# Optimization experiments

Measured on AMD Instinct MI355X. Metric: run time of the kernel, lower is better.

Reference implementation:

```python
import math
import jax, jax.numpy as jnp
from jax import lax

D_MODEL = 1024
BATCH = 4
SEQ = 4096
DEPTH = 4

GRID_W = 64
CTX_LEN = 256
N_MIXERS = 4
Q_BLOCK = 128
NORM_EPS = 1e-6
NEG_INF = -1e30
ROPE_BASE = 10000.0
ROPE_DIM = 64

MLA_HEADS = 8
MLA_Q_RANK = 384
MLA_KV_RANK = 256
MLA_NOPE = 128
MLA_ROPE = ROPE_DIM
MLA_V = 128
MLA_WIDTH = MLA_HEADS * MLA_V

HY_WIDTH = D_MODEL
HY_ORDER = 2
HY_SHORT = 3
HY_EMB = 33
HY_BANDS = (HY_EMB - 1) // 2
HY_FILT_HIDDEN = 64
HY_DECAY_TARGET = 1e-2
HY_FAST_DECAY = 0.3
HY_SLOW_DECAY = 1.5

SWA_Q_HEADS = 16
SWA_KV_HEADS = 4
SWA_GROUP = SWA_Q_HEADS // SWA_KV_HEADS
SWA_HEAD_DIM = ROPE_DIM
SWA_WINDOW = 128
SWA_WIDTH = SWA_Q_HEADS * SWA_HEAD_DIM

CF_WIDTH = D_MODEL
CF_KERNEL = 31


def n_layers_of(m):
    return len(range(m, DEPTH, N_MIXERS))


def rmsnorm(x, g):
    xf = x.astype(jnp.float32)
    y = xf * lax.rsqrt(jnp.mean(xf * xf, axis=-1, keepdims=True) + NORM_EPS)
    return (y * g.astype(jnp.float32)).astype(x.dtype)


def layernorm(x, g, b):
    xf = x.astype(jnp.float32)
    mu = jnp.mean(xf, axis=-1, keepdims=True)
    xc = xf - mu
    var = jnp.mean(xc * xc, axis=-1, keepdims=True)
    return (xc * lax.rsqrt(var + NORM_EPS) * g.astype(jnp.float32) + b.astype(jnp.float32)).astype(x.dtype)


def modulate(h, shift, scale):
    return h * (1 + scale) + shift


def grid_rope(L, dim, dtype):
    rows = L // GRID_W
    row = jnp.repeat(jnp.arange(rows, dtype=jnp.float32), GRID_W)
    col = jnp.tile(jnp.arange(GRID_W, dtype=jnp.float32), rows)
    n_freq = dim // 4
    inv = ROPE_BASE ** (-jnp.arange(n_freq, dtype=jnp.float32) / n_freq)
    ang = jnp.concatenate([row[:, None] * inv, col[:, None] * inv], axis=-1)
    return jnp.cos(ang).astype(dtype), jnp.sin(ang).astype(dtype)


def apply_rope(x, cos, sin):
    half = x.shape[-1] // 2
    x1, x2 = x[..., :half], x[..., half:]
    return jnp.concatenate([x1 * cos - x2 * sin, x1 * sin + x2 * cos], axis=-1)


def depthwise_conv(u, w, b):
    K, C = w.shape
    pad = (K - 1) // 2
    y = lax.conv_general_dilated(u, w[:, None, :].astype(u.dtype), window_strides=(1,),
                                 padding=[(pad, pad)], dimension_numbers=('NWC', 'WIO', 'NWC'),
                                 feature_group_count=C)
    return y + b


def to_blocks(t):
    B, L = t.shape[:2]
    return jnp.moveaxis(t.reshape(B, L // Q_BLOCK, Q_BLOCK, *t.shape[2:]), 1, 0)


def from_blocks(o):
    nb, B, Q = o.shape[:3]
    return jnp.moveaxis(o, 0, 1).reshape(B, nb * Q, *o.shape[3:])


def mla_mixer(a, ac, cos, sin, w_in, q_norm_g, kv_norm_g, w_uq, w_ukv, w_out, ctx_out):
    B, L, _ = a.shape
    splits = [MLA_Q_RANK, MLA_Q_RANK + MLA_KV_RANK, MLA_Q_RANK + MLA_KV_RANK + MLA_ROPE]

    def project(t):
        n = t.shape[1]
        cq, ckv, k_rope, gate = jnp.split(t @ w_in, splits, axis=-1)
        q = (rmsnorm(cq, q_norm_g) @ w_uq).reshape(B, n, MLA_HEADS, MLA_NOPE + MLA_ROPE)
        kv = (rmsnorm(ckv, kv_norm_g) @ w_ukv).reshape(B, n, MLA_HEADS, MLA_NOPE + MLA_V)
        return q[..., :MLA_NOPE], q[..., MLA_NOPE:], kv[..., :MLA_NOPE], k_rope, kv[..., MLA_NOPE:], gate

    qn, qr, kn, kr, v, gate = project(a)
    qr = apply_rope(qr, cos[:, None, :], sin[:, None, :])
    kr = apply_rope(kr, cos, sin)
    qnc, qrc, knc, krc, vc, gatec = project(ac)
    scale = (MLA_NOPE + MLA_ROPE) ** -0.5

    def scores(qn_, qr_, kn_, kr_):
        s = jnp.einsum('bqhd,bkhd->bhqk', qn_, kn_) + jnp.einsum('bqhr,bkr->bhqk', qr_, kr_)
        return s.astype(jnp.float32) * scale

    def attend(blk):
        qn_b, qr_b = blk
        s = jnp.concatenate([scores(qn_b, qr_b, kn, kr), scores(qn_b, qr_b, knc, krc)], axis=-1)
        p = jax.nn.softmax(s, axis=-1).astype(v.dtype)
        return (jnp.einsum('bhqk,bkhd->bqhd', p[..., :L], v)
                + jnp.einsum('bhqk,bkhd->bqhd', p[..., L:], vc))

    o = from_blocks(lax.map(attend, (to_blocks(qn), to_blocks(qr)))).reshape(B, L, MLA_WIDTH)
    y = (o * jax.nn.silu(gate)) @ w_out
    yc = None
    if ctx_out:
        pc = jax.nn.softmax(scores(qnc, qrc, knc, krc), axis=-1).astype(vc.dtype)
        oc = jnp.einsum('bhqk,bkhd->bqhd', pc, vc).reshape(B, -1, MLA_WIDTH)
        yc = (oc * jax.nn.silu(gatec)) @ w_out
    return y, yc


def hyena_filter_spectra(L, w_in, w_hid, b, freq, w_out):
    f32 = jnp.float32
    t = jnp.linspace(0.0, 1.0, L, dtype=f32)[:, None]
    wpos = (2.0 * math.pi / L) * jnp.arange(L, dtype=f32)[:, None]
    bands = jnp.linspace(1e-4, HY_BANDS - 1, HY_BANDS, dtype=f32)[None, :]
    hdn = jnp.concatenate([t, jnp.cos(bands * wpos), -jnp.sin(bands * wpos)], axis=-1)
    b, freq = b.astype(f32), freq.astype(f32)
    for k, w in enumerate((w_in, w_hid[0], w_hid[1])):
        hdn = jnp.sin(freq[k] * (hdn @ w.astype(f32) + b[k]))
    h = (hdn @ w_out.astype(f32)).reshape(L, HY_ORDER, 2, HY_WIDTH)
    deltas = jnp.abs(jnp.linspace(math.log(HY_DECAY_TARGET) / HY_FAST_DECAY,
                                  math.log(HY_DECAY_TARGET) / HY_SLOW_DECAY, HY_WIDTH, dtype=f32))
    h = h * jnp.exp(-t * deltas)[:, None, None, :]
    hf, hb = h[:, :, 0], h[:, :, 1]
    k_circ = jnp.concatenate([hf[:1] + hb[:1], hf[1:], jnp.zeros_like(hf[:1]), hb[:0:-1]], axis=0)
    return jnp.fft.rfft(k_circ, axis=0)


def fft_long_conv(u, spec):
    L = u.shape[1]
    U = jnp.fft.rfft(u.astype(jnp.float32), n=2 * L, axis=1)
    return jnp.fft.irfft(U * spec, n=2 * L, axis=1)[:, :L].astype(u.dtype)


def hyena_seq(t, w_in, conv_w, conv_b, spec, bias, w_out):
    u, gate = jnp.split(t @ w_in, [(HY_ORDER + 1) * HY_WIDTH], axis=-1)
    u = depthwise_conv(u, conv_w, conv_b)
    v, *gates = jnp.split(u, HY_ORDER + 1, axis=-1)
    z = v
    for o in range(HY_ORDER):
        z = gates[o] * (fft_long_conv(z, spec[:, o]) + z * bias[o])
    return (z * jax.nn.silu(gate)) @ w_out


def swa_mixer(a, ac, cos, sin, w_in, sink, w_out, ctx_out):
    B, L, _ = a.shape
    nq = SWA_Q_HEADS * SWA_HEAD_DIM
    nkv = SWA_KV_HEADS * SWA_HEAD_DIM

    def project(t):
        n = t.shape[1]
        q, k, v, gate = jnp.split(t @ w_in, [nq, nq + nkv, nq + 2 * nkv], axis=-1)
        return (q.reshape(B, n, SWA_KV_HEADS, SWA_GROUP, SWA_HEAD_DIM),
                k.reshape(B, n, SWA_KV_HEADS, SWA_HEAD_DIM),
                v.reshape(B, n, SWA_KV_HEADS, SWA_HEAD_DIM), gate)

    q, k, v, gate = project(a)
    q = apply_rope(q, cos[:, None, None, :], sin[:, None, None, :])
    k = apply_rope(k, cos[:, None, :], sin[:, None, :])
    qc, kc, vc, gatec = project(ac)
    scale = SWA_HEAD_DIM ** -0.5
    sink_logit = sink.astype(jnp.float32).reshape(SWA_KV_HEADS, SWA_GROUP, 1, 1)

    def softmax_with_sink(parts, n_q):
        s_sink = jnp.broadcast_to(sink_logit, (B, SWA_KV_HEADS, SWA_GROUP, n_q, 1))
        p = jax.nn.softmax(jnp.concatenate([*parts, s_sink], axis=-1), axis=-1)
        return p[..., :-1].astype(v.dtype)

    span = Q_BLOCK + 2 * SWA_WINDOW
    pad = ((0, 0), (SWA_WINDOW, SWA_WINDOW), (0, 0), (0, 0))
    kp, vp = jnp.pad(k, pad), jnp.pad(v, pad)
    rel = jnp.arange(span)[None, :] - jnp.arange(Q_BLOCK)[:, None]
    band = (rel >= 0) & (rel <= 2 * SWA_WINDOW)

    def attend(args):
        j, q_b = args
        start = j * Q_BLOCK
        k_b = lax.dynamic_slice_in_dim(kp, start, span, axis=1)
        v_b = lax.dynamic_slice_in_dim(vp, start, span, axis=1)
        kpos = start - SWA_WINDOW + jnp.arange(span)
        valid = band & ((kpos >= 0) & (kpos < L))[None, :]
        s_win = jnp.einsum('bqhgd,bkhd->bhgqk', q_b, k_b).astype(jnp.float32) * scale
        s_win = jnp.where(valid, s_win, NEG_INF)
        s_ctx = jnp.einsum('bqhgd,bkhd->bhgqk', q_b, kc).astype(jnp.float32) * scale
        p = softmax_with_sink([s_win, s_ctx], Q_BLOCK)
        return (jnp.einsum('bhgqk,bkhd->bqhgd', p[..., :span], v_b)
                + jnp.einsum('bhgqk,bkhd->bqhgd', p[..., span:], vc))

    o = from_blocks(lax.map(attend, (jnp.arange(L // Q_BLOCK), to_blocks(q)))).reshape(B, L, SWA_WIDTH)
    y = (o * jax.nn.silu(gate)) @ w_out
    yc = None
    if ctx_out:
        s = jnp.einsum('bqhgd,bkhd->bhgqk', qc, kc).astype(jnp.float32) * scale
        pc = softmax_with_sink([s], qc.shape[1])
        oc = jnp.einsum('bhgqk,bkhd->bqhgd', pc, vc).reshape(B, -1, SWA_WIDTH)
        yc = (oc * jax.nn.silu(gatec)) @ w_out
    return y, yc


def conformer_seq(t, w_in, dw_w, dw_b, ln_g, ln_b, w_out):
    a, b, gate = jnp.split(t @ w_in, 3, axis=-1)
    u = a * jax.nn.sigmoid(b)
    u = depthwise_conv(u, dw_w, dw_b)
    u = jax.nn.silu(layernorm(u, ln_g, ln_b))
    return (u * jax.nn.silu(gate)) @ w_out


def setup_inputs(seed: int = 0) -> dict:
    key = jax.random.key(seed)
    ks = iter(jax.random.split(key, 40))
    D = D_MODEL
    f32 = jnp.float32

    def nrm(shape, std):
        return jax.random.normal(next(ks), shape, f32) * std

    def gain(shape):
        return 1.0 + nrm(shape, 0.02)

    nA, nB, nC, nD = (n_layers_of(m) for m in range(N_MIXERS))
    mla_in = MLA_Q_RANK + MLA_KV_RANK + MLA_ROPE + MLA_WIDTH
    swa_in = SWA_Q_HEADS * SWA_HEAD_DIM + 2 * SWA_KV_HEADS * SWA_HEAD_DIM + SWA_WIDTH
    return {
        "x": nrm((BATCH, SEQ, D), 1.0),
        "c": nrm((BATCH, D), 1.0),
        "ctx": nrm((BATCH, CTX_LEN, D), 1.0),
        "c_ctx": nrm((D,), 1.0),
        "norm_g": gain((DEPTH, D)),
        "ada_w": nrm((DEPTH, D, 3 * D), 0.5 * D ** -0.5),
        "ada_b": nrm((DEPTH, 3 * D), 0.02),
        "final_g": gain((D,)),
        "mla_w_in": nrm((nA, D, mla_in), D ** -0.5),
        "mla_q_norm_g": gain((nA, MLA_Q_RANK)),
# ... rest of the reference not shown
```

## Files before the change

kernel.hip:

```cpp
#include <hip/hip_runtime.h>
#include <hip/hip_cooperative_groups.h>
#include <cstdio>
#include <cstdint>
namespace cg = cooperative_groups;

typedef unsigned short bf16_t;
typedef __attribute__((ext_vector_type(8))) short bf16x8;
typedef __attribute__((ext_vector_type(4))) float f32x4;
typedef __attribute__((ext_vector_type(2))) float f32x2;
typedef __attribute__((ext_vector_type(4))) unsigned u32x4;
typedef __attribute__((ext_vector_type(2))) unsigned u32x2;

#define NT 512
#define DYN_LDS 139264
#ifndef PROBE_REPS
#define PROBE_REPS 1, 1, 1, 1, 1, 1, 1, 1
#endif
#define DI __device__ __forceinline__

constexpr int NLAT = 16384, NCTX = 1024, NTOK = 17408, SEQ = 4096, LCTX = 256, KEYS = 4352;
constexpr float LOG2E = 1.4426950408889634f;
constexpr size_t XCD_BAR_BYTES = 3456 * 4;

constexpr size_t al(size_t x) { return (x + 255) & ~(size_t)255; }
constexpr size_t O_W_MLA_IN = 0;
constexpr size_t O_W_UQ = O_W_MLA_IN + al((size_t)1792 * 1024 * 2);
constexpr size_t O_W_UKV = O_W_UQ + al((size_t)1536 * 384 * 2);
constexpr size_t O_W_MLA_OUT = O_W_UKV + al((size_t)2048 * 256 * 2);
constexpr size_t O_W_HY_IN = O_W_MLA_OUT + al((size_t)1024 * 1024 * 2);
constexpr size_t O_W_HY_OUT = O_W_HY_IN + al((size_t)4096 * 1024 * 2);
constexpr size_t O_W_SWA_IN = O_W_HY_OUT + al((size_t)1024 * 1024 * 2);
constexpr size_t O_W_SWA_OUT = O_W_SWA_IN + al((size_t)2560 * 1024 * 2);
constexpr size_t O_W_CF_IN = O_W_SWA_OUT + al((size_t)1024 * 1024 * 2);
constexpr size_t O_W_CF_OUT = O_W_CF_IN + al((size_t)3072 * 1024 * 2);
constexpr size_t O_MOD = O_W_CF_OUT + al((size_t)1024 * 1024 * 2);
constexpr size_t O_HDN = O_MOD + al((size_t)4 * 5 * 3072 * 4);
constexpr size_t O_HDNC = O_HDN + al((size_t)64 * 4096 * 4);
constexpr size_t O_HDNB = O_HDNC + al((size_t)64 * 256 * 4);
constexpr size_t O_ROPE = O_HDNB + al((size_t)4096 * 64 * 2);
constexpr size_t O_RSS = O_ROPE + al((size_t)4096 * 32 * 8);
constexpr size_t O_XC = O_RSS + al((size_t)2 * NTOK * 4);
constexpr size_t O_ACT = O_XC + al((size_t)NCTX * 1024 * 4);
constexpr size_t O_T = O_ACT + al((size_t)NTOK * 1024 * 2);
constexpr size_t O_CQ = O_T;
constexpr size_t O_CKV = O_CQ + al((size_t)NTOK * 384 * 2);
constexpr size_t O_SG0 = O_CKV + al((size_t)NTOK * 256 * 2);
constexpr size_t O_Q = O_SG0 + al((size_t)NTOK * 1024 * 2);
constexpr size_t O_KP = O_Q + al((size_t)NTOK * 1536 * 2);
constexpr size_t O_END0 = O_KP + al((size_t)NTOK * 1536 * 2);
constexpr size_t O_UT = O_T;
constexpr size_t O_FFT = O_UT + al((size_t)4096 * NTOK * 2);
constexpr size_t O_END1 = O_FFT + (size_t)256 * 131072;
constexpr size_t O_QS = O_T;
constexpr size_t O_KS = O_QS + al((size_t)NTOK * 1024 * 2);
constexpr size_t O_VT2 = O_KS + al((size_t)NTOK * 256 * 2);
constexpr size_t O_SG2 = O_VT2 + al((size_t)16 * 64 * KEYS * 2);
constexpr size_t O_U3 = O_T;
constexpr size_t O_SG3 = O_U3 + al((size_t)NLAT * 1024 * 2);
constexpr size_t O_BAR = (O_END0 > O_END1 ? O_END0 : O_END1);
constexpr size_t WS_NEED = O_BAR + XCD_BAR_BYTES;

struct P {
  const float* in[33];
  float* out;
  unsigned char* ws;
  int reps[8];
};

DI int otid() { int t = threadIdx.x; asm volatile("" : "+v"(t)); return t; }
template <class T> DI T* opq(T* p) { asm volatile("" : "+s"(p)); return p; }
DI bf16_t f2bf(float x) { unsigned r; asm("v_cvt_pk_bf16_f32 %0, %1, %1" : "=v"(r) : "v"(x)); return (bf16_t)r; }
DI float bf2f(bf16_t v) { return __uint_as_float(((unsigned)v) << 16); }
DI unsigned pack2(float a, float b) { unsigned r; asm("v_cvt_pk_bf16_f32 %0, %1, %2" : "=v"(r) : "v"(a), "v"(b)); return r; }
DI float siluf(float x) { return x * __builtin_amdgcn_rcpf(1.f + __expf(-x)); }
DI float sigmf(float x) { return __builtin_amdgcn_rcpf(1.f + __expf(-x)); }
DI float wave_sum(float v) {
#pragma unroll
  for (int o = 32; o >= 1; o >>= 1) v += __shfl_xor(v, o, 64);
  return v;
}
DI void store4bf(bf16_t* p, float a, float b, float c, float d) {
  uint2 v; v.x = pack2(a, b); v.y = pack2(c, d);
  *(uint2*)p = v;
}
DI f32x4 mfma16(bf16x8 a, bf16x8 b, f32x4 c) { return __builtin_amdgcn_mfma_f32_16x16x32_bf16(a, b, c, 0, 0, 0); }

DI int tok_modrow(int tok) { return tok < NLAT ? (tok >> 12) : 4; }
DI int tok_batch(int tok) { return tok < NLAT ? (tok >> 12) : ((tok - NLAT) >> 8); }
DI int tok_key(int tok) { return tok < NLAT ? (tok & 4095) : (SEQ + ((tok - NLAT) & 255)); }
DI int key_perm(int key) { const int x = key & 31; return (key & ~31) | (((x >> 2) & 3) * 8 + (x >> 4) * 4 + (x & 3)); }

constexpr int GLD = 72;
template <class Epi>
DI void gemm_tile(const bf16_t* __restrict__ W, const bf16_t* __restrict__ X, int K, int f0, int t0, char* smem, const Epi& epi) {
  bf16_t* sW = (bf16_t*)smem;
  bf16_t* sX = sW + 128 * GLD;
  const int tid = otid(), lane = tid & 63, wave = tid >> 6;
  const int wf = wave >> 2, wt = wave & 3;
  const int lr = lane & 15, lq = lane >> 4;
  f32x4 acc[4][4];
#pragma unroll
  for (int i = 0; i < 4; ++i)
#pragma unroll
    for (int j = 0; j < 4; ++j) acc[i][j] = (f32x4){0.f, 0.f, 0.f, 0.f};
  u32x4 rwA[2], rxA[4], rwB[2], rxB[4];
  const int crow = tid >> 3, ccol = (tid & 7) * 8;
  const bf16_t* Wp = W + (size_t)(f0 + crow) * K + ccol;
  const bf16_t* Xp = X + (size_t)(t0 + crow) * K + ccol;
#define G_LOAD(RW, RX, KOFF)                                                            \
  {                                                                                     \
    _Pragma("unroll") for (int i = 0; i < 2; ++i) RW[i] = *(const u32x4*)(Wp + (size_t)(64 * i) * K + (KOFF)); \
    _Pragma("unroll") for (int i = 0; i < 4; ++i) RX[i] = *(const u32x4*)(Xp + (size_t)(64 * i) * K + (KOFF)); \
// ... 299 lines not shown
#pragma unroll
          for (int j = 0; j < 4; ++j) {
            const int d = fi * 16 + 4 * lq + j;
            float2 cs = rope[pos * 32 + d];
            float x1 = acc[fi][ti][j], x2 = acc[fi + 2][ti][j];
            o1[j] = (x1 * cs.x - x2 * cs.y) * sc; o2[j] = (x1 * cs.y + x2 * cs.x) * sc;
          }
          bf16_t* base = q + (size_t)tok * 1536 + f0 + fi * 16 + 4 * lq;
          store4bf(base, o1[0], o1[1], o1[2], o1[3]);
          store4bf(base + 32, o2[0], o2[1], o2[2], o2[3]);
        }
      } else {
#pragma unroll
        for (int fi = 0; fi < 4; ++fi) {
          f32x4 v = acc[fi][ti];
          store4bf(q + (size_t)tok * 1536 + f0 + fi * 16 + 4 * lq, v[0] * sc, v[1] * sc, v[2] * sc, v[3] * sc);
        }
      }
    }
  }
};

struct EpiUkv {
  bf16_t *kp, *vt; const float* rss;
  template <int NTI> DI void operator()(int f0, int t0, f32x4 (&acc)[4][NTI]) const {
    const int lane = otid() & 63, lr = lane & 15, lq = lane >> 4;
    const int h = f0 >> 8, r = f0 & 255;
#pragma unroll
    for (int ti = 0; ti < NTI; ++ti) {
      const int tok = t0 + ti * 16 + lr;
      const float rs = rsqrtf(rss[NTOK + tok] * (1.f / 256.f) + 1e-6f);
      if (r < 128) {
#pragma unroll
        for (int fi = 0; fi < 4; ++fi) {
          f32x4 v = acc[fi][ti] * rs;
          store4bf(kp + ((size_t)tok * 8 + h) * 192 + r + fi * 16 + 4 * lq, v[0], v[1], v[2], v[3]);
        }
      } else {
        const int b = tok_batch(tok), key = key_perm(tok_key(tok));
#pragma unroll
        for (int fi = 0; fi < 4; ++fi)
#pragma unroll
          for (int j = 0; j < 4; ++j) {
            const int dv = r - 128 + fi * 16 + 4 * lq + j;
            vt[((size_t)(b * 8 + h) * 128 + dv) * KEYS + key] = f2bf(acc[fi][ti][j] * rs);
          }
      }
    }
  }
};

struct EpiRes {
  const float *sl, *sc; float *xl, *xc; const float* mod; bool dry;
  template <int NTI> DI void operator()(int f0, int t0, f32x4 (&acc)[4][NTI]) const {
    if (dry) return;
    const int lane = otid() & 63, lr = lane & 15, lq = lane >> 4;
#pragma unroll
    for (int ti = 0; ti < NTI; ++ti) {
      const int tok = t0 + ti * 16 + lr;
      const size_t ro = tok < NLAT ? (size_t)tok * 1024 : (size_t)(tok - NLAT) * 1024;
      const float* xs = (tok < NLAT ? sl : sc) + ro;
      float* xr = (tok < NLAT ? xl : xc) + ro;
      const float* g = mod + tok_modrow(tok) * 3072 + 2048;
#pragma unroll
      for (int fi = 0; fi < 4; ++fi) {
        const int f = f0 + fi * 16 + 4 * lq;
        float4 xv = *(const float4*)(xs + f);
        float4 gv = *(const float4*)(g + f);
        f32x4 v = acc[fi][ti];
        xv.x += gv.x * v[0]; xv.y += gv.y * v[1]; xv.z += gv.z * v[2]; xv.w += gv.w * v[3];
        *(float4*)(xr + f) = xv;
      }
    }
  }
};

struct EpiHyIn {
  bf16_t* ut;
  template <int NTI> DI void operator()(int f0, int t0, f32x4 (&acc)[4][NTI]) const {
    const int lane = otid() & 63, lr = lane & 15, lq = lane >> 4;
    const bool gate = f0 >= 3072;
#pragma unroll
    for (int fi = 0; fi < 4; ++fi)
#pragma unroll
      for (int ti = 0; ti < NTI; ++ti) {
        const int tok = t0 + ti * 16 + lr;
#pragma unroll
        for (int j = 0; j < 4; ++j) {
          const int f = f0 + fi * 16 + 4 * lq + j;
          float v = acc[fi][ti][j];
          if (gate) v = siluf(v);
          ut[(size_t)f * NTOK + tok] = f2bf(v);
        }
      }
  }
};

struct EpiSwaIn {
  bf16_t *qs, *ks, *vt, *sg; const float2* rope;
  template <int NTI> DI void operator()(int f0, int t0, f32x4 (&acc)[4][NTI]) const {
    const int lane = otid() & 63, lr = lane & 15, lq = lane >> 4;
    const float sc = 0.125f * LOG2E;
#pragma unroll
    for (int ti = 0; ti < NTI; ++ti) {
      const int tok = t0 + ti * 16 + lr;
      const int pos = tok & 4095;
      if (f0 < 1280) {
        const bool isq = f0 < 1024;
        const float s = isq ? sc : 1.f;
        bf16_t* dst = isq ? qs + (size_t)tok * 1024 + f0 : ks + (size_t)tok * 256 + (f0 - 1024);
#pragma unroll
        for (int fi = 0; fi < 2; ++fi) {
          float o1[4], o2[4];
#pragma unroll
          for (int j = 0; j < 4; ++j) {
            const int d = fi * 16 + 4 * lq + j;
            float x1 = acc[fi][ti][j], x2 = acc[fi + 2][ti][j];
            if (tok < NLAT) { float2 cs = rope[pos * 32 + d]; o1[j] = (x1 * cs.x - x2 * cs.y) * s; o2[j] = (x1 * cs.y + x2 * cs.x) * s; }
            else { o1[j] = x1 * s; o2[j] = x2 * s; }
          }
          store4bf(dst + fi * 16 + 4 * lq, o1[0], o1[1], o1[2], o1[3]);
          store4bf(dst + 32 + fi * 16 + 4 * lq, o2[0], o2[1], o2[2], o2[3]);
        }
      } else if (f0 < 1536) {
        const int g = (f0 - 1280) >> 6;
        const int b = tok_batch(tok), key = key_perm(tok_key(tok));
#pragma unroll
        for (int fi = 0; fi < 4; ++fi)
#pragma unroll
          for (int j = 0; j < 4; ++j) {
            const int dv = fi * 16 + 4 * lq + j;
            vt[((size_t)(b * 4 + g) * 64 + dv) * KEYS + key] = f2bf(acc[fi][ti][j]);
          }
      } else {
#pragma unroll
        for (int fi = 0; fi < 4; ++fi) {
          f32x4 v = acc[fi][ti];
          store4bf(sg + (size_t)tok * 1024 + (f0 - 1536) + fi * 16 + 4 * lq, siluf(v[0]), siluf(v[1]), siluf(v[2]), siluf(v[3]));
        }
      }
    }
  }
};

struct EpiCfIn {
  bf16_t *u3, *sg;
  template <int NTI> DI void operator()(int f0, int t0, f32x4 (&acc)[4][NTI]) const {
    const int lane = otid() & 63, lr = lane & 15, lq = lane >> 4;
#pragma unroll
    for (int ti = 0; ti < NTI; ++ti) {
      const int tok = t0 + ti * 16 + lr;
      if (f0 < 2048) {
        const int c0 = (f0 >> 6) * 32;
#pragma unroll
        for (int fi = 0; fi < 2; ++fi) {
          f32x4 a = acc[fi][ti], b = acc[fi + 2][ti];
          store4bf(u3 + (size_t)tok * 1024 + c0 + fi * 16 + 4 * lq, a[0] * sigmf(b[0]), a[1] * sigmf(b[1]), a[2] * sigmf(b[2]), a[3] * sigmf(b[3]));
        }
      } else {
#pragma unroll
        for (int fi = 0; fi < 4; ++fi) {
          f32x4 v = acc[fi][ti];
          store4bf(sg + (size_t)tok * 1024 + (f0 - 2048) + fi * 16 + 4 * lq, siluf(v[0]), siluf(v[1]), siluf(v[2]), siluf(v[3]));
        }
      }
    }
  }
};

template <int MODE>
DI void transpose_w(const float* __restrict__ src, int K, int N, bf16_t* __restrict__ dst, char* smem, const float* __restrict__ kscale = nullptr) {
  float* tile = (float*)smem;
  const int tid = otid();
  const int nkt = K / 64, nnt = N / 64;
  for (int t = blockIdx.x; t < nkt * nnt; t += gridDim.x) {
    const int k0 = (t % nkt) * 64, n0 = (t / nkt) * 64;
    __syncthreads();
#pragma unroll
    for (int i = 0; i < 8; ++i) {
      const int e = tid + NT * i, kk = e >> 6, nn = e & 63;
      tile[kk * 65 + nn] = src[(size_t)(k0 + kk) * N + n0 + nn] * (kscale ? kscale[k0 + kk] : 1.f);
    }
    __syncthreads();
    const int nn = tid >> 3, kc = tid & 7;
    int n = n0 + nn;
    if (MODE == 1) {
      if (n < 1024) n = (n >> 5) * 64 + (n & 31);
      else if (n < 2048) { const int c = n - 1024; n = (c >> 5) * 64 + 32 + (c & 31); }
    }
    uint4 v;
    v.x = pack2(tile[(kc * 8 + 0) * 65 + nn], tile[(kc * 8 + 1) * 65 + nn]);
    v.y = pack2(tile[(kc * 8 + 2) * 65 + nn], tile[(kc * 8 + 3) * 65 + nn]);
    v.z = pack2(tile[(kc * 8 + 4) * 65 + nn], tile[(kc * 8 + 5) * 65 + nn]);
    v.w = pack2(tile[(kc * 8 + 6) * 65 + nn], tile[(kc * 8 + 7) * 65 + nn]);
    *(uint4*)(dst + (size_t)n * K + k0 + kc * 8) = v;
  }
  __syncthreads();
}

DI void phase0(const P& p, char* smem) {
  const int tid = otid(), lane = tid & 63, wave = tid >> 6;
  unsigned char* ws = p.ws;
  transpose_w<0>(p.in[8], 1024, 1728, (bf16_t*)(ws + O_W_MLA_IN), smem);
  for (size_t i = (size_t)blockIdx.x * NT + tid; i < (size_t)64 * 1024 / 2; i += (size_t)gridDim.x * NT)
    ((unsigned*)(ws + O_W_MLA_IN + (size_t)1728 * 1024 * 2))[i] = 0u;
  transpose_w<0>(p.in[11], 384, 1536, (bf16_t*)(ws + O_W_UQ), smem, p.in[9]);
  transpose_w<0>(p.in[12], 256, 2048, (bf16_t*)(ws + O_W_UKV), smem, p.in[10]);
  for (int i = blockIdx.x * NT + tid; i < 2 * NTOK; i += gridDim.x * NT) ((float*)(ws + O_RSS))[i] = 0.f;
  transpose_w<0>(p.in[13], 1024, 1024, (bf16_t*)(ws + O_W_MLA_OUT), smem);
  transpose_w<0>(p.in[14], 1024, 4096, (bf16_t*)(ws + O_W_HY_IN), smem);
  transpose_w<0>(p.in[23], 1024, 1024, (bf16_t*)(ws + O_W_HY_OUT), smem);
  transpose_w<0>(p.in[24], 1024, 2560, (bf16_t*)(ws + O_W_SWA_IN), smem);
  transpose_w<0>(p.in[26], 1024, 1024, (bf16_t*)(ws + O_W_SWA_OUT), smem);
  transpose_w<1>(p.in[27], 1024, 3072, (bf16_t*)(ws + O_W_CF_IN), smem);
  transpose_w<0>(p.in[32], 1024, 1024, (bf16_t*)(ws + O_W_CF_OUT), smem);
  {
    float* sS = (float*)smem;
    float* red = sS + 5 * 1024;
    __syncthreads();
    for (int i = tid; i < 5 * 1024; i += NT) {
      const int r = i >> 10, k = i & 1023;
      const float v = r < 4 ? p.in[1][r * 1024 + k] : p.in[3][k];
      sS[i] = siluf(v);
    }
    __syncthreads();
    float* mod = (float*)(ws + O_MOD);
    for (int it = blockIdx.x; it < 4 * 48; it += gridDim.x) {
      const int layer = it / 48, col = (it % 48) * 64 + lane;
      const float* w = p.in[5] + ((size_t)layer * 1024 + wave * 128) * 3072 + col;
      float a0 = 0, a1 = 0, a2 = 0, a3 = 0, a4 = 0;
#pragma unroll 8
      for (int k = 0; k < 128; ++k) {
        const float wv = w[(size_t)k * 3072];
        const int kk = wave * 128 + k;
        a0 += sS[kk] * wv; a1 += sS[1024 + kk] * wv; a2 += sS[2048 + kk] * wv; a3 += sS[3072 + kk] * wv; a4 += sS[4096 + kk] * wv;
      }
      red[(wave * 5 + 0) * 64 + lane] = a0; red[(wave * 5 + 1) * 64 + lane] = a1; red[(wave * 5 + 2) * 64 + lane] = a2;
      red[(wave * 5 + 3) * 64 + lane] = a3; red[(wave * 5 + 4) * 64 + lane] = a4;
      __syncthreads();
      if (tid < 320) {
        const int r = tid >> 6, c = tid & 63;
        float s = 0;
#pragma unroll
        for (int w8 = 0; w8 < 8; ++w8) s += red[(w8 * 5 + r) * 64 + c];
        const int cc = (it % 48) * 64 + c;
        mod[(layer * 5 + r) * 3072 + cc] = s + p.in[6][layer * 3072 + cc];
      }
      __syncthreads();
    }
  }
  {
    float2* rope = (float2*)(ws + O_ROPE);
    for (int i = blockIdx.x * NT + tid; i < 4096 * 32; i += gridDim.x * NT) {
      const int pos = i >> 5, d = i & 31;
      const float inv = exp2f(-(float)(d & 15) * (13.287712379549449f / 16.f));
      const float ang = (float)(d < 16 ? (pos >> 6) : (pos & 63)) * inv;
      float s, c; sincosf(ang, &s, &c);
      rope[i] = make_float2(c, s);
    }
  }
  {
    float* swin = (float*)smem;
    float* swh = swin + 33 * 64;
    float* shall = swh + 2 * 64 * 64;
    float* sh = shall + wave * 64;
    const float* fb = p.in[19];
    const float* ff = p.in[20];
    __syncthreads();
    for (int i = tid; i < 33 * 64; i += NT) swin[i] = p.in[17][i];
    for (int i = tid; i < 2 * 64 * 64; i += NT) swh[i] = p.in[18][i];
    __syncthreads();
    const float f0 = ff[lane], f1 = ff[64 + lane], f2 = ff[128 + lane], b0 = fb[lane], b1 = fb[64 + lane], b2 = fb[128 + lane];
    for (int item = blockIdx.x * 8 + wave; item < SEQ + LCTX; item += gridDim.x * 8) {
      const bool isc = item >= SEQ;
      const int t = isc ? item - SEQ : item;
      const int Lf = isc ? LCTX : SEQ;
      const float tl = (float)t / (float)(Lf - 1);
      const float wpos = (6.283185307179586f / (float)Lf) * (float)t;
      float e = 0.f;
      if (lane == 0) e = tl;
      else if (lane < 33) {
        const int kb = (lane - 1) & 15;
        const float band = 1e-4f + (float)kb * ((15.f - 1e-4f) / 15.f);
        const float a = band * wpos;
        e = lane < 17 ? cosf(a) : -sinf(a);
      }
      sh[lane] = e;
      __builtin_amdgcn_wave_barrier();
      float acc = 0.f;
#pragma unroll 11
      for (int i = 0; i < 33; ++i) acc += sh[i] * swin[i * 64 + lane];
      float hv = sinf(f0 * (acc + b0));
      __builtin_amdgcn_wave_barrier();
      sh[lane] = hv;
      __builtin_amdgcn_wave_barrier();
      acc = 0.f;
#pragma unroll 16
      for (int i = 0; i < 64; ++i) acc += sh[i] * swh[i * 64 + lane];
      hv = sinf(f1 * (acc + b1));
      __builtin_amdgcn_wave_barrier();
      sh[lane] = hv;
      __builtin_amdgcn_wave_barrier();
      acc = 0.f;
#pragma unroll 16
      for (int i = 0; i < 64; ++i) acc += sh[i] * swh[4096 + i * 64 + lane];
      hv = sinf(f2 * (acc + b2));
      __builtin_amdgcn_wave_barrier();
      if (isc) ((float*)(ws + O_HDNC))[lane * LCTX + t] = hv;
      else { ((float*)(ws + O_HDN))[lane * SEQ + t] = hv; ((bf16_t*)(ws + O_HDNB))[t * 64 + lane] = f2bf(hv); }
    }
    __syncthreads();
  }
}

DI void phase_norm(const P& p, int layer, int ntok) {
  const int lane = otid() & 63, wave = otid() >> 6;
  const float* xc = layer == 0 ? p.in[2] : (const float*)(p.ws + O_XC);
  const float* xlat = layer == 0 ? p.in[0] : p.out;
  const float* mod = (const float*)(p.ws + O_MOD) + layer * 5 * 3072;
  const float* g = p.in[4] + layer * 1024;
  bf16_t* act = (bf16_t*)(p.ws + O_ACT);
  for (int row0 = (blockIdx.x * 8 + wave) * 4; row0 < ntok; row0 += gridDim.x * 32) {
    f32x4 v[4][4];
#pragma unroll
    for (int r = 0; r < 4; ++r) {
      const int row = row0 + r;
      const float* x = row < NLAT ? xlat + (size_t)row * 1024 : xc + (size_t)(row - NLAT) * 1024;
#pragma unroll
      for (int i = 0; i < 4; ++i) v[r][i] = ((const f32x4*)x)[lane + 64 * i];
    }
    const float* m = mod + tok_modrow(row0) * 3072;
#pragma unroll
    for (int r = 0; r < 4; ++r) {
      float ss = 0.f;
#pragma unroll
      for (int i = 0; i < 4; ++i) ss += v[r][i].x * v[r][i].x + v[r][i].y * v[r][i].y + v[r][i].z * v[r][i].z + v[r][i].w * v[r][i].w;
      ss = wave_sum(ss);
      const float rstd = rsqrtf(ss * (1.f / 1024.f) + 1e-6f);
#pragma unroll
      for (int i = 0; i < 4; ++i) {
        const int c = (lane + 64 * i) * 4;
        const f32x4 gv = *(const f32x4*)(g + c), sh = *(const f32x4*)(m + c), sc = *(const f32x4*)(m + 1024 + c);
        store4bf(act + (size_t)(row0 + r) * 1024 + c, v[r][i].x * rstd * gv.x * (1.f + sc.x) + sh.x, v[r][i].y * rstd * gv.y * (1.f + sc.y) + sh.y,
                 v[r][i].z * rstd * gv.z * (1.f + sc.z) + sh.z, v[r][i].w * rstd * gv.w * (1.f + sc.w) + sh.w);
      }
    }
  }
}

template <int PER>
DI void small_norm(bf16_t* buf, const float* g) {
  const int lane = otid() & 63, wave = otid() >> 6;
  for (int row = blockIdx.x * 8 + wave; row < NTOK; row += gridDim.x * 8) {
    bf16_t* r = buf + (size_t)row * (64 * PER);
    float v[PER]; float ss = 0.f;
#pragma unroll
    for (int i = 0; i < PER; ++i) { v[i] = bf2f(r[lane + 64 * i]); ss += v[i] * v[i]; }
    ss = wave_sum(ss);
    const float rstd = rsqrtf(ss / (float)(64 * PER) + 1e-6f);
#pragma unroll
    for (int i = 0; i < PER; ++i) r[lane + 64 * i] = f2bf(v[i] * rstd * g[lane + 64 * i]);
  }
}

DI void phase_final(const P& p) {
// ... 689 lines not shown
  unsigned sum, cnt, mine, sp = 0u;
  for (;;) {
    sum = 0u; cnt = 0u; mine = 0u;
#pragma unroll
    for (unsigned j = 0; j < 16; ++j) { const unsigned c = xb_ld(&bar[XB_XCNT(j)]); sum += c; cnt += (c > 0u) ? 1u : 0u; mine = (j == x) ? c : mine; }
    if (sum == G) break;
    __builtin_amdgcn_s_sleep(1);
    if ((++sp & 255u) == 0u) { if (xb_ld(&bar[XB_TMO])) break; if (sp > XB_SPIN_CAP) { atomicAdd(&bar[XB_TMO], 1u); break; } }
  }
  nloc = mine > 0u ? mine : 1u; nx = cnt > 0u ? cnt : 1u;
}
__device__ __attribute__((noinline)) void xcd_barrier(unsigned* bbar, unsigned bx, volatile LAS unsigned* bst, bool leader) {
  XcdBarrier b; b.bar = bbar; b.x = bx; b.st = bst;
  asm volatile("s_waitcnt vmcnt(0)" ::: "memory");
  __syncthreads();
  if (leader) {
    unsigned* bar = b.bar;
    __builtin_amdgcn_s_waitcnt(0);
    unsigned nloc = b.st[0], nx = b.st[1];
    if (nloc == 0u) { xcd_barrier_complete(bar, b.x, nloc, nx); b.st[0] = nloc; b.st[1] = nx; }
    const unsigned old = xb_add(&bar[XB_XSUB(b.x)], 1u);
    const unsigned gen = old / nloc;
    if (old + 1u == (gen + 1u) * nloc) {
      __builtin_amdgcn_fence(__ATOMIC_RELEASE, "agent");
      asm volatile("s_waitcnt vmcnt(0)" ::: "memory");
      const unsigned og = xb_add(&bar[XB_TOP], 1u);
      const unsigned tg = og / nx;
      if (og + 1u == (tg + 1u) * nx) xb_add(&bar[XB_TOPGEN], 1u);
      else XB_SPIN(xb_ld(&bar[XB_TOPGEN]) == tg, bar);
      __builtin_amdgcn_fence(__ATOMIC_ACQUIRE, "agent");
      xb_add(&bar[XB_XGEN(b.x)], 1u);
      asm volatile("s_waitcnt vmcnt(0)" ::: "memory");
    } else {
      XB_SPIN(xb_ld(&bar[XB_XGEN(b.x)]) == gen, bar);
      __builtin_amdgcn_fence(__ATOMIC_ACQUIRE, "agent");
      asm volatile("s_waitcnt vmcnt(0)" ::: "memory");
    }
  }
  __syncthreads();
}

__global__ void __launch_bounds__(NT) mega(P p) {
  cg::grid_group grid = cg::this_grid();
  extern __shared__ __attribute__((aligned(16))) char smem[];
  __shared__ float aux[256];
  __shared__ uint4 xb_words;
  if (threadIdx.x == 0) xb_words = make_uint4(0u, 0u, 0u, 0u);
  __syncthreads();
  const XcdBarrier xb = xcd_barrier_post((unsigned*)(p.ws + O_BAR), (volatile LAS unsigned*)&xb_words);
  if (p.reps[7] == 0x7fffffff) grid.sync();

#define REP(g) for (int rep_ = 0; rep_ < p.reps[g]; ++rep_)
  REP(0) { phase0(p, smem); xcd_barrier(xb.bar, xb.x, xb.st, otid() == 0); }
  REP(1) { phase_norm(p, 0, NTOK); xcd_barrier(xb.bar, xb.x, xb.st, otid() == 0); }
  REP(2) {
    unsigned char* ws = opq(p.ws); const bf16_t* act = (const bf16_t*)(ws + O_ACT); const float2* rope = (const float2*)(ws + O_ROPE); (void)act; (void)rope;
    EpiMlaIn e{(bf16_t*)(ws + O_CQ), (bf16_t*)(ws + O_CKV), (bf16_t*)(ws + O_KP), (bf16_t*)(ws + O_SG0), rope, (float*)(ws + O_RSS)};
    gemm_phase256((const bf16_t*)(ws + O_W_MLA_IN), act, 1024, 1792, NTOK, smem, e, rep_ + 1 < p.reps[2]);
    xcd_barrier(xb.bar, xb.x, xb.st, otid() == 0);
  }
  REP(2) {
    unsigned char* ws = opq(p.ws); const bf16_t* act = (const bf16_t*)(ws + O_ACT); const float2* rope = (const float2*)(ws + O_ROPE); (void)act; (void)rope;
    EpiUq e1{(bf16_t*)(ws + O_Q), rope, (const float*)(ws + O_RSS)};
    EpiUkv e2{(bf16_t*)(ws + O_KP), (bf16_t*)(ws + O_ACT), (const float*)(ws + O_RSS)};
    TileWalk tw(14, 68);
    int ft, tt;
    while (tw.next(ft, tt)) {
      if (ft < 6) gemm_tile8p((const bf16_t*)(ws + O_W_UQ), (const bf16_t*)(ws + O_CQ), 384, ft * 256, tt * 256, smem, e1, rep_ + 1 < p.reps[2]);
      else gemm_tile8p((const bf16_t*)(ws + O_W_UKV), (const bf16_t*)(ws + O_CKV), 256, (ft - 6) * 256, tt * 256, smem, e2, rep_ + 1 < p.reps[2]);
    }
    xcd_barrier(xb.bar, xb.x, xb.st, otid() == 0);
  }
  REP(4) { phase_mla_attn(p, smem, rep_ + 1 < p.reps[4]); xcd_barrier(xb.bar, xb.x, xb.st, otid() == 0); }
  REP(3) {
    unsigned char* ws = opq(p.ws); const bf16_t* act = (const bf16_t*)(ws + O_ACT); float* xc = (float*)(ws + O_XC); float* mod = (float*)(ws + O_MOD); (void)act;
    EpiRes e{p.in[0], p.in[2], p.out, xc, mod + 0 * 5 * 3072, rep_ + 1 < p.reps[3]};
    gemm_phase256((const bf16_t*)(ws + O_W_MLA_OUT), (const bf16_t*)(ws + O_SG0), 1024, 1024, NTOK, smem, e);
    xcd_barrier(xb.bar, xb.x, xb.st, otid() == 0);
  }
  REP(1) { phase_norm(p, 1, NTOK); xcd_barrier(xb.bar, xb.x, xb.st, otid() == 0); }
  REP(2) {
    unsigned char* ws = opq(p.ws); const bf16_t* act = (const bf16_t*)(ws + O_ACT); const float2* rope = (const float2*)(ws + O_ROPE); (void)act; (void)rope;
    EpiHyIn e{(bf16_t*)(ws + O_UT)};
    gemm_phase256((const bf16_t*)(ws + O_W_HY_IN), act, 1024, 4096, NTOK, smem, e, rep_ + 1 < p.reps[2]);
    xcd_barrier(xb.bar, xb.x, xb.st, otid() == 0);
  }
  REP(5) { phase_hyena(p, smem, aux, rep_ + 1 < p.reps[5]); xcd_barrier(xb.bar, xb.x, xb.st, otid() == 0); }
  phase_hy_transpose(p, smem);
  xcd_barrier(xb.bar, xb.x, xb.st, otid() == 0);
  REP(3) {
    unsigned char* ws = opq(p.ws); const bf16_t* act = (const bf16_t*)(ws + O_ACT); float* xc = (float*)(ws + O_XC); float* mod = (float*)(ws + O_MOD); (void)act;
    EpiRes e{p.out, xc, p.out, xc, mod + 1 * 5 * 3072, rep_ + 1 < p.reps[3]};
    gemm_phase256((const bf16_t*)(ws + O_W_HY_OUT), act, 1024, 1024, NTOK, smem, e);
    xcd_barrier(xb.bar, xb.x, xb.st, otid() == 0);
  }
  REP(1) { phase_norm(p, 2, NTOK); xcd_barrier(xb.bar, xb.x, xb.st, otid() == 0); }
  REP(2) {
    unsigned char* ws = opq(p.ws); const bf16_t* act = (const bf16_t*)(ws + O_ACT); const float2* rope = (const float2*)(ws + O_ROPE); (void)act; (void)rope;
    EpiSwaIn e{(bf16_t*)(ws + O_QS), (bf16_t*)(ws + O_KS), (bf16_t*)(ws + O_VT2), (bf16_t*)(ws + O_SG2), rope};
    gemm_phase256((const bf16_t*)(ws + O_W_SWA_IN), act, 1024, 2560, NTOK, smem, e, rep_ + 1 < p.reps[2]);
    xcd_barrier(xb.bar, xb.x, xb.st, otid() == 0);
  }
  REP(6) { phase_swa_attn(p, smem, rep_ + 1 < p.reps[6]); xcd_barrier(xb.bar, xb.x, xb.st, otid() == 0); }
  REP(3) {
    unsigned char* ws = opq(p.ws); const bf16_t* act = (const bf16_t*)(ws + O_ACT); float* xc = (float*)(ws + O_XC); float* mod = (float*)(ws + O_MOD); (void)act;
    EpiRes e{p.out, xc, p.out, xc, mod + 2 * 5 * 3072, rep_ + 1 < p.reps[3]};
    gemm_phase256((const bf16_t*)(ws + O_W_SWA_OUT), (const bf16_t*)(ws + O_SG2), 1024, 1024, NLAT, smem, e);
    xcd_barrier(xb.bar, xb.x, xb.st, otid() == 0);
  }
  REP(1) { phase_norm(p, 3, NLAT); xcd_barrier(xb.bar, xb.x, xb.st, otid() == 0); }
  REP(2) {
    unsigned char* ws = opq(p.ws); const bf16_t* act = (const bf16_t*)(ws + O_ACT); const float2* rope = (const float2*)(ws + O_ROPE); (void)act; (void)rope;
    EpiCfIn e{(bf16_t*)(ws + O_U3), (bf16_t*)(ws + O_SG3)};
    gemm_phase256((const bf16_t*)(ws + O_W_CF_IN), act, 1024, 3072, NLAT, smem, e, rep_ + 1 < p.reps[2]);
    xcd_barrier(xb.bar, xb.x, xb.st, otid() == 0);
  }
  REP(7) { phase_cfconv(p, smem); xcd_barrier(xb.bar, xb.x, xb.st, otid() == 0); }
  REP(3) {
    unsigned char* ws = opq(p.ws); const bf16_t* act = (const bf16_t*)(ws + O_ACT); float* xc = (float*)(ws + O_XC); float* mod = (float*)(ws + O_MOD); (void)act;
    EpiRes e{p.out, xc, p.out, xc, mod + 3 * 5 * 3072, rep_ + 1 < p.reps[3]};
    gemm_phase256((const bf16_t*)(ws + O_W_CF_OUT), act, 1024, 1024, NLAT, smem, e);
    xcd_barrier(xb.bar, xb.x, xb.st, otid() == 0);
  }
  phase_final(p);
}

extern "C" void kernel_launch(void* const* d_in, const int* in_sizes, int n_in, void* d_out, int out_size, void* d_ws, size_t ws_size,
                              hipStream_t stream) {
  static int grid = 0;
  if (grid == 0) {
    if (n_in != 33 || ws_size < WS_NEED) {
      fprintf(stderr, "kernel_launch: need 33 inputs and >= %zu bytes of workspace; got n_in %d, ws %zu\n", (size_t)WS_NEED, n_in, ws_size);
      grid = -1;
      return;
    }
    int dev = 0, cus = 0, per_cu = 0;
    hipGetDevice(&dev);
    hipDeviceGetAttribute(&cus, hipDeviceAttributeMultiprocessorCount, dev);
    if (hipFuncSetAttribute((const void*)mega, hipFuncAttributeMaxDynamicSharedMemorySize, DYN_LDS) != hipSuccess) { fprintf(stderr, "hipFuncSetAttribute failed\n"); grid = -1; return; }
    hipOccupancyMaxActiveBlocksPerMultiprocessor(&per_cu, mega, NT, DYN_LDS);
    int g = cus * per_cu;
    if (g > 256) g = 256;
    if (g < 1) g = 256;
    grid = g;
  }
  if (grid < 0) return;
  P p{};
  for (int i = 0; i < 33; ++i) p.in[i] = (const float*)d_in[i];
  p.out = (float*)d_out;
  p.ws = (unsigned char*)d_ws;
  { const int r[8] = {PROBE_REPS}; for (int i = 0; i < 8; ++i) p.reps[i] = r[i]; }
  if (hipMemsetAsync((char*)d_ws + O_BAR, 0, XCD_BAR_BYTES, stream) != hipSuccess) { fprintf(stderr, "memset of barrier words failed\n"); return; }
  void* args[] = {&p};
  hipError_t e = hipLaunchCooperativeKernel((void*)mega, dim3(grid), dim3(NT), args, DYN_LDS, stream);
  if (e != hipSuccess) fprintf(stderr, "cooperative launch failed: %s (grid %d)\n", hipGetErrorString(e), grid);
}
```

Baseline: 2.119 ms.

## Fuse pre-RMSNorm and adaLN modulation into residual and input-projection GEMM epilogues

Removes the standalone norm phases for layers 1-3 and their grid barriers. The residual epilogue now also writes the gamma and (1+scale) modulated, un-normalised activation in bf16 and atomically accumulates per-token sums of squares. The next input GEMM applies rstd and a precomputed shift@W bias in its epilogue; a new phase computes those shift-times-weight bias rows once. This trades extra epilogue loads, atomics and a small fp32 matvec phase for two fewer full passes over activations and fewer global barriers, and it changes the rounding order.

Measured after the change: 2.106 ms. About the same (-0.6%).

```diff
diff --git a/kernel.hip b/kernel.hip
--- a/kernel.hip
+++ b/kernel.hip
@@ -39,7 +39,9 @@
 constexpr size_t O_HDNB = O_HDNC + al((size_t)64 * 256 * 4);
 constexpr size_t O_ROPE = O_HDNB + al((size_t)4096 * 64 * 2);
 constexpr size_t O_RSS = O_ROPE + al((size_t)4096 * 32 * 8);
-constexpr size_t O_XC = O_RSS + al((size_t)2 * NTOK * 4);
+constexpr size_t O_RSSL = O_RSS + al((size_t)2 * NTOK * 4);
+constexpr size_t O_SW = O_RSSL + al((size_t)3 * NTOK * 4);
+constexpr size_t O_XC = O_SW + al((size_t)5 * 9728 * 4);
 constexpr size_t O_ACT = O_XC + al((size_t)NCTX * 1024 * 4);
 constexpr size_t O_T = O_ACT + al((size_t)NTOK * 1024 * 2);
 constexpr size_t O_CQ = O_T;
@@ -58,6 +60,7 @@
 constexpr size_t O_U3 = O_T;
 constexpr size_t O_SG3 = O_U3 + al((size_t)NLAT * 1024 * 2);
 constexpr size_t O_BAR = (O_END0 > O_END1 ? O_END0 : O_END1);
+constexpr size_t O_XG2 = O_T + (size_t)96 * 1024 * 1024;
 constexpr size_t WS_NEED = O_BAR + XCD_BAR_BYTES;
 
 struct P {
@@ -463,6 +466,7 @@
 
 struct EpiRes {
   const float *sl, *sc; float *xl, *xc; const float* mod; bool dry;
+  bf16_t* xg; const float* gn; const float* modn; float* rssn;
   template <int NTI> DI void operator()(int f0, int t0, f32x4 (&acc)[4][NTI]) const {
     if (dry) return;
     const int lane = otid() & 63, lr = lane & 15, lq = lane >> 4;
@@ -472,7 +476,9 @@
       const size_t ro = tok < NLAT ? (size_t)tok * 1024 : (size_t)(tok - NLAT) * 1024;
       const float* xs = (tok < NLAT ? sl : sc) + ro;
       float* xr = (tok < NLAT ? xl : xc) + ro;
-      const float* g = mod + tok_modrow(tok) * 3072 + 2048;
+      const int mr = tok_modrow(tok);
+      const float* g = mod + mr * 3072 + 2048;
+      float ss = 0.f;
 #pragma unroll
       for (int fi = 0; fi < 4; ++fi) {
         const int f = f0 + fi * 16 + 4 * lq;
@@ -481,6 +487,34 @@
         f32x4 v = acc[fi][ti];
         xv.x += gv.x * v[0]; xv.y += gv.y * v[1]; xv.z += gv.z * v[2]; xv.w += gv.w * v[3];
         *(float4*)(xr + f) = xv;
+        if (xg) {
+          ss += xv.x * xv.x + xv.y * xv.y + xv.z * xv.z + xv.w * xv.w;
+          const float4 gg = *(const float4*)(gn + f), sn = *(const float4*)(modn + mr * 3072 + 1024 + f);
+          store4bf(xg + (size_t)tok * 1024 + f, xv.x * gg.x * (1.f + sn.x), xv.y * gg.y * (1.f + sn.y), xv.z * gg.z * (1.f + sn.z), xv.w * gg.w * (1.f + sn.w));
+        }
+      }
+      if (xg) {
+        ss += __shfl_xor(ss, 16, 64);
+        ss += __shfl_xor(ss, 32, 64);
+        if (lq == 0) atomicAdd(rssn + tok, ss);
+      }
+    }
+  }
+};
+struct PreNorm {
+  const float* rss; const float* sw; int nf;
+  template <int NTI> DI void apply(int f0, int t0, f32x4 (&acc)[4][NTI]) const {
+    const int lane = otid() & 63, lr = lane & 15, lq = lane >> 4;
+#pragma unroll
+    for (int ti = 0; ti < NTI; ++ti) {
+      const int tok = t0 + ti * 16 + lr;
+      const float rstd = rsqrtf(rss[tok] * (1.f / 1024.f) + 1e-6f);
+      const float* sr = sw + (size_t)tok_modrow(tok) * nf + f0 + 4 * lq;
+#pragma unroll
+      for (int fi = 0; fi < 4; ++fi) {
+        const float4 sv = *(const float4*)(sr + fi * 16);
+        acc[fi][ti][0] = acc[fi][ti][0] * rstd + sv.x; acc[fi][ti][1] = acc[fi][ti][1] * rstd + sv.y;
+        acc[fi][ti][2] = acc[fi][ti][2] * rstd + sv.z; acc[fi][ti][3] = acc[fi][ti][3] * rstd + sv.w;
       }
     }
   }
@@ -488,7 +522,9 @@
 
 struct EpiHyIn {
   bf16_t* ut;
+  PreNorm pn;
   template <int NTI> DI void operator()(int f0, int t0, f32x4 (&acc)[4][NTI]) const {
+    pn.apply(f0, t0, acc);
     const int lane = otid() & 63, lr = lane & 15, lq = lane >> 4;
     const bool gate = f0 >= 3072;
 #pragma unroll
@@ -509,7 +545,9 @@
 
 struct EpiSwaIn {
   bf16_t *qs, *ks, *vt, *sg; const float2* rope;
+  PreNorm pn;
   template <int NTI> DI void operator()(int f0, int t0, f32x4 (&acc)[4][NTI]) const {
+    pn.apply(f0, t0, acc);
     const int lane = otid() & 63, lr = lane & 15, lq = lane >> 4;
     const float sc = 0.125f * LOG2E;
 #pragma unroll
@@ -556,7 +594,9 @@
 
 struct EpiCfIn {
   bf16_t *u3, *sg;
+  PreNorm pn;
   template <int NTI> DI void operator()(int f0, int t0, f32x4 (&acc)[4][NTI]) const {
+    pn.apply(f0, t0, acc);
     const int lane = otid() & 63, lr = lane & 15, lq = lane >> 4;
 #pragma unroll
     for (int ti = 0; ti < NTI; ++ti) {
@@ -617,7 +657,7 @@
     ((unsigned*)(ws + O_W_MLA_IN + (size_t)1728 * 1024 * 2))[i] = 0u;
   transpose_w<0>(p.in[11], 384, 1536, (bf16_t*)(ws + O_W_UQ), smem, p.in[9]);
   transpose_w<0>(p.in[12], 256, 2048, (bf16_t*)(ws + O_W_UKV), smem, p.in[10]);
-  for (int i = blockIdx.x * NT + tid; i < 2 * NTOK; i += gridDim.x * NT) ((float*)(ws + O_RSS))[i] = 0.f;
+  for (int i = blockIdx.x * NT + tid; i < 5 * NTOK; i += gridDim.x * NT) ((float*)(ws + O_RSS))[i] = 0.f;
   transpose_w<0>(p.in[13], 1024, 1024, (bf16_t*)(ws + O_W_MLA_OUT), smem);
   transpose_w<0>(p.in[14], 1024, 4096, (bf16_t*)(ws + O_W_HY_IN), smem);
   transpose_w<0>(p.in[23], 1024, 1024, (bf16_t*)(ws + O_W_HY_OUT), smem);
@@ -722,6 +762,53 @@
     }
     __syncthreads();
   }
+}
+
+DI void phase_shiftw(const P& p, char* smem) {
+  const int tid = otid(), lane = tid & 63, wave = tid >> 6;
+  float* sS = (float*)smem;
+  float* red = sS + 5 * 1024;
+  const float* mod = (const float*)(p.ws + O_MOD);
+  float* sw = (float*)(p.ws + O_SW);
+  int cur = -1;
+  for (int it = blockIdx.x; it < 64 + 40 + 48; it += gridDim.x) {
+    const int L = it < 64 ? 1 : (it < 104 ? 2 : 3);
+    const int chunk = it < 64 ? it : (it < 104 ? it - 64 : it - 104);
+    const int N = L == 1 ? 4096 : (L == 2 ? 2560 : 3072);
+    const float* W = L == 1 ? p.in[14] : (L == 2 ? p.in[24] : p.in[27]);
+    float* out = sw + (L == 1 ? 0 : (L == 2 ? 5 * 4096 : 5 * (4096 + 2560)));
+    __syncthreads();
+    if (cur != L) {
+      for (int i = tid; i < 5 * 1024; i += NT) sS[i] = mod[(L * 5 + (i >> 10)) * 3072 + (i & 1023)];
+      cur = L;
+    }
+    __syncthreads();
+    const int col = chunk * 64 + lane;
+    const float* w = W + (size_t)(wave * 128) * N + col;
+    float a0 = 0, a1 = 0, a2 = 0, a3 = 0, a4 = 0;
+#pragma unroll 8
+    for (int k = 0; k < 128; ++k) {
+      const float wv = w[(size_t)k * N];
+      const int kk = wave * 128 + k;
+      a0 += sS[kk] * wv; a1 += sS[1024 + kk] * wv; a2 += sS[2048 + kk] * wv; a3 += sS[3072 + kk] * wv; a4 += sS[4096 + kk] * wv;
+    }
+    red[(wave * 5 + 0) * 64 + lane] = a0; red[(wave * 5 + 1) * 64 + lane] = a1; red[(wave * 5 + 2) * 64 + lane] = a2;
+    red[(wave * 5 + 3) * 64 + lane] = a3; red[(wave * 5 + 4) * 64 + lane] = a4;
+    __syncthreads();
+    if (tid < 320) {
+      const int r = tid >> 6, c = tid & 63;
+      float sum = 0;
+#pragma unroll
+      for (int w8 = 0; w8 < 8; ++w8) sum += red[(w8 * 5 + r) * 64 + c];
+      int n = chunk * 64 + c;
+      if (L == 3) {
+        if (n < 1024) n = (n >> 5) * 64 + (n & 31);
+        else if (n < 2048) { const int cc = n - 1024; n = (cc >> 5) * 64 + 32 + (cc & 31); }
+      }
+      out[r * N + n] = sum;
+    }
+  }
+  __syncthreads();
 }
 
 DI void phase_norm(const P& p, int layer, int ntok) {
@@ -1517,7 +1604,7 @@
 
 #define REP(g) for (int rep_ = 0; rep_ < p.reps[g]; ++rep_)
   REP(0) { phase0(p, smem); xcd_barrier(xb.bar, xb.x, xb.st, otid() == 0); }
-  REP(1) { phase_norm(p, 0, NTOK); xcd_barrier(xb.bar, xb.x, xb.st, otid() == 0); }
+  REP(1) { phase_norm(p, 0, NTOK); phase_shiftw(p, smem); xcd_barrier(xb.bar, xb.x, xb.st, otid() == 0); }
   REP(2) {
     unsigned char* ws = opq(p.ws); const bf16_t* act = (const bf16_t*)(ws + O_ACT); const float2* rope = (const float2*)(ws + O_ROPE); (void)act; (void)rope;
     EpiMlaIn e{(bf16_t*)(ws + O_CQ), (bf16_t*)(ws + O_CKV), (bf16_t*)(ws + O_KP), (bf16_t*)(ws + O_SG0), rope, (float*)(ws + O_RSS)};
@@ -1539,14 +1626,13 @@
   REP(4) { phase_mla_attn(p, smem, rep_ + 1 < p.reps[4]); xcd_barrier(xb.bar, xb.x, xb.st, otid() == 0); }
   REP(3) {
     unsigned char* ws = opq(p.ws); const bf16_t* act = (const bf16_t*)(ws + O_ACT); float* xc = (float*)(ws + O_XC); float* mod = (float*)(ws + O_MOD); (void)act;
-    EpiRes e{p.in[0], p.in[2], p.out, xc, mod + 0 * 5 * 3072, rep_ + 1 < p.reps[3]};
+    EpiRes e{p.in[0], p.in[2], p.out, xc, mod + 0 * 5 * 3072, rep_ + 1 < p.reps[3], (bf16_t*)(ws + O_ACT), p.in[4] + 1 * 1024, mod + 1 * 5 * 3072, (float*)(ws + O_RSSL) + 0 * NTOK};
     gemm_phase256((const bf16_t*)(ws + O_W_MLA_OUT), (const bf16_t*)(ws + O_SG0), 1024, 1024, NTOK, smem, e);
     xcd_barrier(xb.bar, xb.x, xb.st, otid() == 0);
   }
-  REP(1) { phase_norm(p, 1, NTOK); xcd_barrier(xb.bar, xb.x, xb.st, otid() == 0); }
   REP(2) {
     unsigned char* ws = opq(p.ws); const bf16_t* act = (const bf16_t*)(ws + O_ACT); const float2* rope = (const float2*)(ws + O_ROPE); (void)act; (void)rope;
-    EpiHyIn e{(bf16_t*)(ws + O_UT)};
+    EpiHyIn e{(bf16_t*)(ws + O_UT), PreNorm{(const float*)(ws + O_RSSL) + 0 * NTOK, (const float*)(ws + O_SW), 4096}};
     gemm_phase256((const bf16_t*)(ws + O_W_HY_IN), act, 1024, 4096, NTOK, smem, e, rep_ + 1 < p.reps[2]);
     xcd_barrier(xb.bar, xb.x, xb.st, otid() == 0);
   }
@@ -1555,35 +1641,33 @@
   xcd_barrier(xb.bar, xb.x, xb.st, otid() == 0);
   REP(3) {
     unsigned char* ws = opq(p.ws); const bf16_t* act = (const bf16_t*)(ws + O_ACT); float* xc = (float*)(ws + O_XC); float* mod = (float*)(ws + O_MOD); (void)act;
-    EpiRes e{p.out, xc, p.out, xc, mod + 1 * 5 * 3072, rep_ + 1 < p.reps[3]};
+    EpiRes e{p.out, xc, p.out, xc, mod + 1 * 5 * 3072, rep_ + 1 < p.reps[3], (bf16_t*)(ws + O_XG2), p.in[4] + 2 * 1024, mod + 2 * 5 * 3072, (float*)(ws + O_RSSL) + 1 * NTOK};
     gemm_phase256((const bf16_t*)(ws + O_W_HY_OUT), act, 1024, 1024, NTOK, smem, e);
     xcd_barrier(xb.bar, xb.x, xb.st, otid() == 0);
   }
-  REP(1) { phase_norm(p, 2, NTOK); xcd_barrier(xb.bar, xb.x, xb.st, otid() == 0); }
   REP(2) {
     unsigned char* ws = opq(p.ws); const bf16_t* act = (const bf16_t*)(ws + O_ACT); const float2* rope = (const float2*)(ws + O_ROPE); (void)act; (void)rope;
-    EpiSwaIn e{(bf16_t*)(ws + O_QS), (bf16_t*)(ws + O_KS), (bf16_t*)(ws + O_VT2), (bf16_t*)(ws + O_SG2), rope};
-    gemm_phase256((const bf16_t*)(ws + O_W_SWA_IN), act, 1024, 2560, NTOK, smem, e, rep_ + 1 < p.reps[2]);
+    EpiSwaIn e{(bf16_t*)(ws + O_QS), (bf16_t*)(ws + O_KS), (bf16_t*)(ws + O_VT2), (bf16_t*)(ws + O_SG2), rope, PreNorm{(const float*)(ws + O_RSSL) + 1 * NTOK, (const float*)(ws + O_SW) + 5 * 4096, 2560}};
+    gemm_phase256((const bf16_t*)(ws + O_W_SWA_IN), (const bf16_t*)(ws + O_XG2), 1024, 2560, NTOK, smem, e, rep_ + 1 < p.reps[2]);
     xcd_barrier(xb.bar, xb.x, xb.st, otid() == 0);
   }
   REP(6) { phase_swa_attn(p, smem, rep_ + 1 < p.reps[6]); xcd_barrier(xb.bar, xb.x, xb.st, otid() == 0); }
   REP(3) {
     unsigned char* ws = opq(p.ws); const bf16_t* act = (const bf16_t*)(ws + O_ACT); float* xc = (float*)(ws + O_XC); float* mod = (float*)(ws + O_MOD); (void)act;
-    EpiRes e{p.out, xc, p.out, xc, mod + 2 * 5 * 3072, rep_ + 1 < p.reps[3]};
+    EpiRes e{p.out, xc, p.out, xc, mod + 2 * 5 * 3072, rep_ + 1 < p.reps[3], (bf16_t*)(ws + O_ACT), p.in[4] + 3 * 1024, mod + 3 * 5 * 3072, (float*)(ws + O_RSSL) + 2 * NTOK};
     gemm_phase256((const bf16_t*)(ws + O_W_SWA_OUT), (const bf16_t*)(ws + O_SG2), 1024, 1024, NLAT, smem, e);
     xcd_barrier(xb.bar, xb.x, xb.st, otid() == 0);
   }
-  REP(1) { phase_norm(p, 3, NLAT); xcd_barrier(xb.bar, xb.x, xb.st, otid() == 0); }
   REP(2) {
     unsigned char* ws = opq(p.ws); const bf16_t* act = (const bf16_t*)(ws + O_ACT); const float2* rope = (const float2*)(ws + O_ROPE); (void)act; (void)rope;
-    EpiCfIn e{(bf16_t*)(ws + O_U3), (bf16_t*)(ws + O_SG3)};
+    EpiCfIn e{(bf16_t*)(ws + O_U3), (bf16_t*)(ws + O_SG3), PreNorm{(const float*)(ws + O_RSSL) + 2 * NTOK, (const float*)(ws + O_SW) + 5 * (4096 + 2560), 3072}};
     gemm_phase256((const bf16_t*)(ws + O_W_CF_IN), act, 1024, 3072, NLAT, smem, e, rep_ + 1 < p.reps[2]);
     xcd_barrier(xb.bar, xb.x, xb.st, otid() == 0);
   }
   REP(7) { phase_cfconv(p, smem); xcd_barrier(xb.bar, xb.x, xb.st, otid() == 0); }
   REP(3) {
     unsigned char* ws = opq(p.ws); const bf16_t* act = (const bf16_t*)(ws + O_ACT); float* xc = (float*)(ws + O_XC); float* mod = (float*)(ws + O_MOD); (void)act;
-    EpiRes e{p.out, xc, p.out, xc, mod + 3 * 5 * 3072, rep_ + 1 < p.reps[3]};
+    EpiRes e{p.out, xc, p.out, xc, mod + 3 * 5 * 3072, rep_ + 1 < p.reps[3], nullptr, nullptr, nullptr, nullptr};
     gemm_phase256((const bf16_t*)(ws + O_W_CF_OUT), act, 1024, 1024, NLAT, smem, e);
     xcd_barrier(xb.bar, xb.x, xb.st, otid() == 0);
   }
```
